# Optimization experiments

Measured on AMD Instinct MI355X. Metric: run time of the kernel, lower is better.

## Reference

```python
"""Hybrid decoder layer: differential attention and RG-LRU recurrence as parallel gated branches.

Post-norm DeepNorm trunk: x <- LayerNorm(alpha * x + M(x)), alpha = (2*DEPTH)^(1/4).
M(x): a single combined input projection whose columns are partitioned into
  [q | k | v | attn SiLU gate | rnn input | rnn SiLU gate | attn merge gate | rnn merge gate].
  Branch A: differential attention (8 heads, q1/q2/k1/k2 of dim 64, v of dim 128),
            partial rotary (theta 5e5) on the first 16 dims of every q/k sub-head,
            (softmax1 - lambda*softmax2) V, per-head RMSNorm * (1 - lambda_init), SiLU gate.
  Branch B: width-4 causal depthwise conv -> RG-LRU (block-diagonal r/i gates, c = 8), SiLU gate.
  Each branch is projected to D_MODEL, the two are merged with per-channel sigmoid gates
  computed from x, then one output projection.
Inputs: x (BATCH, SEQ, D_MODEL) float32 plus per-layer parameters (leading DEPTH axis).
Output: (BATCH, SEQ, D_MODEL).
"""
import math
import jax, jax.numpy as jnp
from jax import lax
import numpy as np

D_MODEL = 1024
BATCH = 8
SEQ = 4096
DEPTH = 1

ATTN_HEADS = 8
ATTN_HEAD_DIM = 64
ATTN_V_DIM = 2 * ATTN_HEAD_DIM
QK_WIDTH = ATTN_HEADS * 2 * ATTN_HEAD_DIM
ATTN_WIDTH = ATTN_HEADS * ATTN_V_DIM
ROPE_THETA = 500000.0
ROPE_DIM = ATTN_HEAD_DIM // 4
Q_BLOCK = 128
SUBLN_EPS = 1e-5
RNN_WIDTH = 1024
RNN_BLOCKS = 8
RNN_BLOCK_DIM = RNN_WIDTH // RNN_BLOCKS
CONV_WIDTH = 4
LRU_C = 8.0
LN_EPS = 1e-5

IN_WIDTHS = (QK_WIDTH, QK_WIDTH, ATTN_WIDTH, ATTN_WIDTH, RNN_WIDTH, RNN_WIDTH, D_MODEL, D_MODEL)
IN_WIDTH = sum(IN_WIDTHS)
IN_SPLITS = tuple(int(s) for s in np.cumsum(IN_WIDTHS)[:-1])


def _rope_partial(t, pos):
    inv = ROPE_THETA ** (-jnp.arange(0, ROPE_DIM, 2, dtype=jnp.float32) / ROPE_DIM)
    ang = pos.astype(jnp.float32)[:, None] * inv[None, :]
    cos = jnp.concatenate([jnp.cos(ang), jnp.cos(ang)], -1)[None, :, None, None, :]
    sin = jnp.concatenate([jnp.sin(ang), jnp.sin(ang)], -1)[None, :, None, None, :]
    tr, tp = t[..., :ROPE_DIM], t[..., ROPE_DIM:]
    half = ROPE_DIM // 2
    rot = jnp.concatenate([-tr[..., half:], tr[..., :half]], -1)
    tr = (tr.astype(jnp.float32) * cos + rot.astype(jnp.float32) * sin).astype(t.dtype)
    return jnp.concatenate([tr, tp], -1)


def _diff_attention(q, k, v, lam):
    B, S = q.shape[0], q.shape[1]
    nb = S // Q_BLOCK
    scale = ATTN_HEAD_DIM ** -0.5
    kh = jnp.transpose(k, (0, 2, 3, 1, 4))
    vh = jnp.transpose(v, (0, 2, 1, 3))
    qb = q.reshape(B, nb, Q_BLOCK, ATTN_HEADS, 2, ATTN_HEAD_DIM).transpose(1, 0, 3, 4, 2, 5)
    k_pos = jnp.arange(S)

    def block(args):
        qi, i = args
        s = jnp.einsum('bhmqd,bhmkd->bhmqk', qi, kh).astype(jnp.float32) * scale
        q_pos = i * Q_BLOCK + jnp.arange(Q_BLOCK)
        mask = k_pos[None, :] <= q_pos[:, None]
        p = jax.nn.softmax(jnp.where(mask, s, -jnp.inf), axis=-1)
        a = p[:, :, 0] - lam * p[:, :, 1]
        return jnp.einsum('bhqk,bhkv->bqhv', a.astype(vh.dtype), vh)

    out = lax.map(block, (qb, jnp.arange(nb)))
    return out.transpose(1, 0, 2, 3, 4).reshape(B, S, ATTN_HEADS, ATTN_V_DIM)


def _causal_conv(x, w, b):
    S = x.shape[1]
    xp = jnp.pad(x, ((0, 0), (CONV_WIDTH - 1, 0), (0, 0)))
    out = b
    for j in range(CONV_WIDTH):
        out = out + w[j] * xp[:, j:j + S]
    return out


def _rg_lru(x, w_a, b_a, w_x, b_x, lam_p):
    B, S, C = x.shape
    xb = x.reshape(B, S, RNN_BLOCKS, RNN_BLOCK_DIM)
    r = jax.nn.sigmoid((jnp.einsum('bsnc,ncd->bsnd', xb, w_a) + b_a).astype(jnp.float32)).reshape(B, S, C)
    i = jax.nn.sigmoid((jnp.einsum('bsnc,ncd->bsnd', xb, w_x) + b_x).astype(jnp.float32)).reshape(B, S, C)
    log_a = -LRU_C * r * jax.nn.softplus(-lam_p.astype(jnp.float32))
    a = jnp.exp(log_a)
    u = jnp.sqrt(-jnp.expm1(2.0 * log_a)) * i * x.astype(jnp.float32)

    def comb(left, right):
        a1, b1 = left
        a2, b2 = right
        return a1 * a2, a2 * b1 + b2

    _, h = lax.associative_scan(comb, (a, u), axis=1)
    return h.astype(x.dtype)


def setup_inputs(seed: int = 0) -> dict:
    key = jax.random.key(seed)
    ks = jax.random.split(key, 20)
    beta = (8.0 * DEPTH) ** -0.25
    nrm = lambda k, shape, s: jax.random.normal(k, shape, jnp.float32) * s
    x = jax.random.normal(ks[0], (BATCH, SEQ, D_MODEL), jnp.float32)
    w_in = nrm(ks[1], (DEPTH, D_MODEL, IN_WIDTH), D_MODEL ** -0.5)
    v0, v1 = IN_SPLITS[1], IN_SPLITS[2]
    w_in = w_in.at[:, :, v0:v1].multiply(beta)
    lam_q1 = nrm(ks[2], (DEPTH, ATTN_HEAD_DIM), 0.1)
    lam_k1 = nrm(ks[3], (DEPTH, ATTN_HEAD_DIM), 0.1)
    lam_q2 = nrm(ks[4], (DEPTH, ATTN_HEAD_DIM), 0.1)
    lam_k2 = nrm(ks[5], (DEPTH, ATTN_HEAD_DIM), 0.1)
    subln_g = 1.0 + nrm(ks[6], (DEPTH, ATTN_V_DIM), 0.02)
    conv_w = nrm(ks[7], (DEPTH, CONV_WIDTH, RNN_WIDTH), CONV_WIDTH ** -0.5)
    conv_b = nrm(ks[8], (DEPTH, RNN_WIDTH), 0.01)
    w_a = nrm(ks[9], (DEPTH, RNN_BLOCKS, RNN_BLOCK_DIM, RNN_BLOCK_DIM), RNN_BLOCK_DIM ** -0.5)
    b_a = nrm(ks[10], (DEPTH, RNN_BLOCKS, RNN_BLOCK_DIM), 0.01)
    w_x = nrm(ks[11], (DEPTH, RNN_BLOCKS, RNN_BLOCK_DIM, RNN_BLOCK_DIM), RNN_BLOCK_DIM ** -0.5)
    b_x = nrm(ks[12], (DEPTH, RNN_BLOCKS, RNN_BLOCK_DIM), 0.01)
    a_c = jax.random.uniform(ks[13], (DEPTH, RNN_WIDTH), jnp.float32, 0.9, 0.999)
    a0 = a_c ** (1.0 / LRU_C)
    lru_lambda = jnp.log(a0) - jnp.log1p(-a0)
    merge_b = nrm(ks[14], (DEPTH, 2 * D_MODEL), 0.01)
    w_attn_proj = nrm(ks[15], (DEPTH, ATTN_WIDTH, D_MODEL), ATTN_WIDTH ** -0.5 * beta)
    w_rnn_proj = nrm(ks[16], (DEPTH, RNN_WIDTH, D_MODEL), RNN_WIDTH ** -0.5 * beta)
    w_out = nrm(ks[17], (DEPTH, D_MODEL, D_MODEL), D_MODEL ** -0.5 * beta)
    ln_g = 1.0 + nrm(ks[18], (DEPTH, D_MODEL), 0.02)
    ln_b = nrm(ks[19], (DEPTH, D_MODEL), 0.01)
    return {"x": x, "w_in": w_in, "lam_q1": lam_q1, "lam_k1": lam_k1, "lam_q2": lam_q2,
            "lam_k2": lam_k2, "subln_g": subln_g, "conv_w": conv_w, "conv_b": conv_b,
            "w_a": w_a, "b_a": b_a, "w_x": w_x, "b_x": b_x, "lru_lambda": lru_lambda,
            "merge_b": merge_b, "w_attn_proj": w_attn_proj, "w_rnn_proj": w_rnn_proj,
            "w_out": w_out, "ln_g": ln_g, "ln_b": ln_b}


def reference(x, w_in, lam_q1, lam_k1, lam_q2, lam_k2, subln_g, conv_w, conv_b, w_a, b_a,
              w_x, b_x, lru_lambda, merge_b, w_attn_proj, w_rnn_proj, w_out, ln_g, ln_b):
    B, S, _ = x.shape
    pos = jnp.arange(S)
    alpha = (2.0 * DEPTH) ** 0.25
    for l in range(DEPTH):
        lambda_init = 0.8 - 0.6 * math.exp(-0.3 * l)
        proj = jnp.einsum('bsd,de->bse', x, w_in[l])
        q, k, v, g_att, x_rnn, g_rnn, m_att, m_rnn = jnp.split(proj, IN_SPLITS, axis=-1)

        q = _rope_partial(q.reshape(B, S, ATTN_HEADS, 2, ATTN_HEAD_DIM), pos)
        k = _rope_partial(k.reshape(B, S, ATTN_HEADS, 2, ATTN_HEAD_DIM), pos)
        v = v.reshape(B, S, ATTN_HEADS, ATTN_V_DIM)
        lam = (jnp.exp(jnp.sum(lam_q1[l].astype(jnp.float32) * lam_k1[l].astype(jnp.float32)))
               - jnp.exp(jnp.sum(lam_q2[l].astype(jnp.float32) * lam_k2[l].astype(jnp.float32)))
               + lambda_init)
        o = _diff_attention(q, k, v, lam).astype(jnp.float32)
        o = o * lax.rsqrt(jnp.mean(o * o, axis=-1, keepdims=True) + SUBLN_EPS)
        o = (o * subln_g[l].astype(jnp.float32) * (1.0 - lambda_init)).astype(x.dtype)
        o = o.reshape(B, S, ATTN_WIDTH) * jax.nn.silu(g_att)
        y_att = jnp.einsum('bse,ed->bsd', o, w_attn_proj[l])

        xc = _causal_conv(x_rnn, conv_w[l], conv_b[l])
        h = _rg_lru(xc, w_a[l], b_a[l], w_x[l], b_x[l], lru_lambda[l])
        y_rnn = jnp.einsum('bse,ed->bsd', h * jax.nn.silu(g_rnn), w_rnn_proj[l])

        gates = jax.nn.sigmoid(jnp.concatenate([m_att, m_rnn], -1) + merge_b[l])
        merged = gates[..., :D_MODEL] * y_att + gates[..., D_MODEL:] * y_rnn
        out = jnp.einsum('bsd,de->bse', merged, w_out[l])

        y = (alpha * x + out).astype(jnp.float32)
        mu = jnp.mean(y, axis=-1, keepdims=True)
        var = jnp.mean(jnp.square(y - mu), axis=-1, keepdims=True)
        y = (y - mu) * lax.rsqrt(var + LN_EPS) * ln_g[l].astype(jnp.float32) + ln_b[l].astype(jnp.float32)
        x = y.astype(x.dtype)
    return x
```

## Files before the change

### kernel.hip

```cpp
#include <hip/hip_runtime.h>
#include <cstdio>
#include <cstdint>
namespace pg8 {
#define PG8_LAS __attribute__((address_space(3)))
typedef unsigned short bf16_t;
typedef short bf16x8 __attribute__((ext_vector_type(8)));
typedef float f32x4 __attribute__((ext_vector_type(4)));
typedef unsigned u32x4 __attribute__((ext_vector_type(4)));
constexpr int BM = 256, BK = 64, HALF = 128, HTB = HALF * BK * 2  , STAGE_BYTES = 8 * HTB, NXCD = 8, WGM = 8;

__host__ __device__ __forceinline__ int lds_byte(int r, int c) { const int st = (r >> 4) * 2 + (c >> 5), rr = r & 15, cc = c & 31, ob = rr * 64 + cc * 2; return st * 1024 + (ob ^ (((ob >> 9) & 1) << 5)); }
__host__ __device__ __forceinline__ void stage_rc(int b, int& R, int& C) { const int st = b / 1024, sb = b % 1024, swz = sb ^ (((sb >> 9) & 1) << 5); R = (st >> 1) * 16 + swz / 64; C = (st & 1) * 32 + (swz % 64) / 2; }
__host__ __device__ __forceinline__ int perm32(int rho) { const int n = rho >> 4, i = rho & 15; return 8 * (i >> 2) + 4 * n + (i & 3); }

struct Unit { int pm, pn, seg; };
struct Gemm { const bf16_t* A; const bf16_t* Bt; int M, N, K; const bf16_t* A2; const bf16_t* Bt2; };

struct StaticOrder {
    int nM, nN, nwg, G, c;
    __host__ __device__ void init(int M, int N, int G_, int c_) { nM = M / BM; nN = N / BM; nwg = nM * nN; G = G_; c = c_; }
    __host__ __device__ bool next(int i, Unit& u) const {
        const long L = (long)i * G + c; if (L >= nwg) return false;
        int wgid = (int)L; { const int q = nwg / NXCD, r = nwg % NXCD, xcd = wgid % NXCD, off = wgid / NXCD; wgid = (xcd < r ? xcd * (q + 1) : r * (q + 1) + (xcd - r) * q) + off; }
        const int nig = WGM * nN, gid = wgid / nig, fm = gid * WGM, gsz = (nM - fm) < WGM ? (nM - fm) : WGM;
// ... 685 lines not shown
  #define GAPB(MF,X,B) do{ MF; X[B]=EX(X[B]); X[B+1]=EX(X[B+1]); X[B+2]=EX(X[B+2]); X[B+3]=EX(X[B+3]); PIN(X); SBAR(); }while(0)
  #define GAPB2(MF,X,B) do{ MF; X[B]=EX(X[B]); X[B+1]=EX(X[B+1]); PIN(X); SBAR(); }while(0)
  #define WFR(i) (bf16x8){wlo[i][0],wlo[i][1],wlo[i][2],wlo[i][3],whi[i][0],whi[i][1],whi[i][2],whi[i][3]}
  #define WRD(i) do{ wlo[i]=vtr(vp_+(8192+((i)>>2)*4096+((i)&3)*1024)); whi[i]=vtr(vp_+(8192+((i)>>2)*4096+((i)&3)*1024+512)); }while(0)
  #define VRD(i) do{ vlo[i]=vtr(vp_+(((i)>>2)*4096+((i)&3)*1024)); vhi[i]=vtr(vp_+(((i)>>2)*4096+((i)&3)*1024+512)); }while(0)
  #define KRD(G,j) do{ if(G){ kload2(kf,kp0+sl_next,j); SBAR(); } }while(0)
  #define STEP(C0,C1,P0,P1,t,GK,GV,GL) do{ SBAR(); \
    const lds_cptr vp_=vp0+2*sl_prev; \
    bf16x8 qa=QLD(0),qb=QLD(1); VRD(0); SBAR(); float sacc=(P0[0]+P0[1]); \
    GAPA(C0=__builtin_amdgcn_mfma_f32_32x32x16_bf16(kf[0],qa,f32x16{},0,0,0), P0[2],P0[3],P0[4],P0[5],     pw0[0]=PKW(P0,0), pw0[1]=PKW(P0,2), pw0); \
    VRD(4); SBAR(); GAPA(C1=__builtin_amdgcn_mfma_f32_32x32x16_bf16(kf[1],qa,f32x16{},0,0,0), P0[6],P0[7],P0[8],P0[9],     pw0[2]=PKW(P0,4), pw0[3]=PKW(P0,6), pw0); \
    qa=QLD(2); VRD(1); SBAR(); GAPA(C0=__builtin_amdgcn_mfma_f32_32x32x16_bf16(kf[2],qb,C0,0,0,0),   P0[10],P0[11],P0[12],P0[13], pw1[0]=PKW(P0,8), pw1[1]=PKW(P0,10), pw1); \
    VRD(5); SBAR(); GAPA(C1=__builtin_amdgcn_mfma_f32_32x32x16_bf16(kf[3],qb,C1,0,0,0),   P0[14],P0[15],P1[0],P1[1],   pw1[2]=PKW(P0,12),pw1[3]=PKW(P0,14), pw1); \
    qb=QLD(3); VRD(2); SBAR(); GAPA(C0=__builtin_amdgcn_mfma_f32_32x32x16_bf16(kf[4],qa,C0,0,0,0),   P1[2],P1[3],P1[4],P1[5],     pw2[0]=PKW(P1,0), pw2[1]=PKW(P1,2), pw2); \
    VRD(6); SBAR(); GAPA(C1=__builtin_amdgcn_mfma_f32_32x32x16_bf16(kf[5],qa,C1,0,0,0),   P1[6],P1[7],P1[8],P1[9],     pw2[2]=PKW(P1,4), pw2[3]=PKW(P1,6), pw2); \
    VRD(3); SBAR(); GAPA(C0=__builtin_amdgcn_mfma_f32_32x32x16_bf16(kf[6],qb,C0,0,0,0),   P1[10],P1[11],P1[12],P1[13], pw3[0]=PKW(P1,8), pw3[1]=PKW(P1,10), pw3); \
    VRD(7); SBAR(); GAPA(C1=__builtin_amdgcn_mfma_f32_32x32x16_bf16(kf[7],qb,C1,0,0,0),   P1[14],P1[15],0.f,0.f,       pw3[2]=PKW(P1,12),pw3[3]=PKW(P1,14), pw3); \
    l_reg+=sacc; \
    _Pragma("unroll") for(int r=0;r<16;++r){C0[r]-=mhat;C1[r]-=mhat;} \
    if(GK){DMA_K((t)+3,sl_cur);} if(GV){DMA_V((t)+1,sl_next);} \
    CMASK(C0,C1,t); \
    { float a=MX3(C0[0],C0[1],C1[0]),b=MX3(C0[2],C0[3],C1[1]); a=MX3(a,C1[2],C1[3]); \
      _Pragma("unroll") for(int r=4;r<16;r+=4){a=MX3(a,C0[r],C0[r+1]);b=MX3(b,C0[r+2],C0[r+3]);a=MX3(a,C1[r],C1[r+1]);b=MX3(b,C1[r+2],C1[r+3]);} \
      float rm=__builtin_fmaxf(a,b); { auto rr=__builtin_amdgcn_permlane32_swap(__float_as_uint(rm),__float_as_uint(rm),false,false); rm=__builtin_fmaxf(__uint_as_float(rr[0]),__uint_as_float(rr[1])); } \
      resc=false; \
      if(__builtin_expect(__any(rm>(float)THRL),0)){ const float dl=__builtin_fmaxf(rm,0.f); mhat+=dl; \
        _Pragma("unroll") for(int r=0;r<16;++r){C0[r]-=dl;C1[r]-=dl;} \
        const float f=__builtin_amdgcn_exp2f(-dl); l_reg*=f; if(hi==0)wsf[r32]=f; resc=true; } } \
    SBAR(); \
    GAPB2(o[0]=__builtin_amdgcn_mfma_f32_32x32x16_bf16(PAF(0),VFR(0),o[0],0,0,0), C0,0); \
    GAPB2(o[1]=__builtin_amdgcn_mfma_f32_32x32x16_bf16(PAF(0),VFR(4),o[1],0,0,0), C0,2); \
    KRD(GL,0); GAPB2(o[0]=__builtin_amdgcn_mfma_f32_32x32x16_bf16(PAF(1),VFR(1),o[0],0,0,0), C0,4); \
    KRD(GL,1); GAPB2(o[1]=__builtin_amdgcn_mfma_f32_32x32x16_bf16(PAF(1),VFR(5),o[1],0,0,0), C0,6); \
    KRD(GL,2); WRD(0); SBAR(); GAPB2(o[0]=__builtin_amdgcn_mfma_f32_32x32x16_bf16(PAF(2),VFR(2),o[0],0,0,0), C0,8); \
    KRD(GL,3); WRD(4); SBAR(); GAPB2(o[1]=__builtin_amdgcn_mfma_f32_32x32x16_bf16(PAF(2),VFR(6),o[1],0,0,0), C0,10); \
    WRD(1); SBAR(); GAPB2(o[0]=__builtin_amdgcn_mfma_f32_32x32x16_bf16(PAF(3),VFR(3),o[0],0,0,0), C0,12); \
    WRD(5); SBAR(); GAPB2(o[1]=__builtin_amdgcn_mfma_f32_32x32x16_bf16(PAF(3),VFR(7),o[1],0,0,0), C0,14); \
    WRD(2); SBAR(); GAPB2(o[2]=__builtin_amdgcn_mfma_f32_32x32x16_bf16(PAF(0),WFR(0),o[2],0,0,0), C1,0); \
    WRD(6); SBAR(); GAPB2(o[3]=__builtin_amdgcn_mfma_f32_32x32x16_bf16(PAF(0),WFR(4),o[3],0,0,0), C1,2); \
    WRD(3); SBAR(); GAPB2(o[2]=__builtin_amdgcn_mfma_f32_32x32x16_bf16(PAF(1),WFR(1),o[2],0,0,0), C1,4); \
    WRD(7); SBAR(); GAPB2(o[3]=__builtin_amdgcn_mfma_f32_32x32x16_bf16(PAF(1),WFR(5),o[3],0,0,0), C1,6); \
    GAPB2(o[2]=__builtin_amdgcn_mfma_f32_32x32x16_bf16(PAF(2),WFR(2),o[2],0,0,0), C1,8); \
    GAPB2(o[3]=__builtin_amdgcn_mfma_f32_32x32x16_bf16(PAF(2),WFR(6),o[3],0,0,0), C1,10); \
    GAPB2(o[2]=__builtin_amdgcn_mfma_f32_32x32x16_bf16(PAF(3),WFR(3),o[2],0,0,0), C1,12); \
    GAPB2(o[3]=__builtin_amdgcn_mfma_f32_32x32x16_bf16(PAF(3),WFR(7),o[3],0,0,0), C1,14); \
    }while(0)
  int t=1;
  #undef CMASK
  #define CMASK(P0,P1,t) do{}while(0)
  for(;t+5<NT;t+=2){
    STEP(pB0,pB1,pA0,pA1,t,true,true,true);     WAIT_BAR(3); RESC(); ROT();
    STEP(pA0,pA1,pB0,pB1,t+1,true,true,true);   WAIT_BAR(3); RESC(); ROT();
  }
  #undef CMASK
  #define CMASK(P0,P1,t) do{int jb_=(t)-(NT-4); if(jb_>=0)cmask(P0,P1,jb_,qrel,hi);}while(0)
  #define ENDW(tt) do{ if((tt)+3<NT){WAIT_BAR(3);} else if((tt)+2<NT){WAIT_BAR(2);} else {WAIT_BAR(0);} }while(0)
  for(;t+1<NT;t+=2){
    STEP(pB0,pB1,pA0,pA1,t,(t+3<NT),(t+1<NT),(t+1<NT));       ENDW(t);   RESC(); ROT();
    STEP(pA0,pA1,pB0,pB1,t+1,(t+4<NT),(t+2<NT),(t+2<NT));     ENDW(t+1); RESC(); ROT();
  }
  STEP(pB0,pB1,pA0,pA1,NT-1,false,false,false); RESC();
  { float sacc=pB0[0]+pB0[1]; _Pragma("unroll") for(int r=2;r<16;++r)sacc+=pB0[r]; _Pragma("unroll") for(int r=0;r<16;++r)sacc+=pB1[r]; l_reg+=sacc;
    pw0=(u32x4){PKW(pB0,0),PKW(pB0,2),PKW(pB0,4),PKW(pB0,6)};pw1=(u32x4){PKW(pB0,8),PKW(pB0,10),PKW(pB0,12),PKW(pB0,14)};pw2=(u32x4){PKW(pB1,0),PKW(pB1,2),PKW(pB1,4),PKW(pB1,6)};pw3=(u32x4){PKW(pB1,8),PKW(pB1,10),PKW(pB1,12),PKW(pB1,14)};
    SBAR(); pv(o,vb0+2*sl_cur,PAF(0),PAF(1),PAF(2),PAF(3)); pv(o+2,vb0+2*sl_cur+8192,PAF(0),PAF(1),PAF(2),PAF(3)); }
  #undef PKW
  #undef PAF
  #undef VFR
  #undef PIN
  #undef MX3
  #undef GAPA
  #undef GAPB
  #undef GAPB2
  #undef QLD
  #undef WFR
  #undef WRD
  #undef EX
  #undef VRD
  #undef KRD
  #undef STEP
  #undef ENDW
  {auto rr=__builtin_amdgcn_permlane32_swap(__float_as_uint(l_reg),__float_as_uint(l_reg),false,false);l_reg=__uint_as_float(rr[0])+__uint_as_float(rr[1]);}
  if(hi==0)wsf[32+r32]=l_reg;asm volatile("s_waitcnt lgkmcnt(0)":::"memory");
  #pragma unroll
  for(int r=0;r<16;++r){const float rl=__builtin_amdgcn_rcpf(wsf[32+crow(r,hi)]); o[0][r]*=rl;o[1][r]*=rl;o[2][r]*=rl;o[3][r]*=rl;}
  float*st=stash+(size_t)(wid*64)*64+lane;
  if(m==0){
    #pragma unroll
    for(int k=0;k<64;++k)st[k*64]=o[k>>4][k&15];
  }else{
    #pragma unroll
    for(int k=0;k<64;++k)o[k>>4][k&15]=st[k*64]-lam*o[k>>4][k&15];
    #pragma unroll
    for(int r=0;r<16;++r){
      float ss=o[0][r]*o[0][r]+o[1][r]*o[1][r]+o[2][r]*o[2][r]+o[3][r]*o[3][r];
      ss+=__shfl_xor(ss,1);ss+=__shfl_xor(ss,2);ss+=__shfl_xor(ss,4);ss+=__shfl_xor(ss,8);ss+=__shfl_xor(ss,16);
      const float rs=1.0f/sqrtf(ss*(1.0f/128.0f)+1e-5f);
      o[0][r]*=rs;o[1][r]*=rs;o[2][r]*=rs;o[3][r]*=rs;}
    float*stg=(float*)(shm+L2_OST)+wid*1024;
    bf16*Gw=GO+(rowbase+q0+wid*QBLK)*DM+h*128;
    #pragma unroll
    for(int d0=0;d0<4;++d0){
      #pragma unroll
      for(int r=0;r<16;++r)stg[crow(r,hi)*32+r32]=o[d0][r];
      asm volatile("s_waitcnt lgkmcnt(0)":::"memory");
      #pragma unroll
      for(int i=0;i<2;++i){const int row=i*16+(lane>>2),ch=lane&3; const float4 va=*(const float4*)(stg+row*32+ch*8), vb_=*(const float4*)(stg+row*32+ch*8+4);
        bf16*gp=Gw+(long)row*DM+d0*32+ch*8; const u32x4 gt=*(const u32x4*)gp;
        const float4 s0=*(const float4*)(subg+d0*32+ch*8), s1=*(const float4*)(subg+d0*32+ch*8+4);
        const float vv[8]={va.x,va.y,va.z,va.w,vb_.x,vb_.y,vb_.z,vb_.w}; const float sg[8]={s0.x,s0.y,s0.z,s0.w,s1.x,s1.y,s1.z,s1.w}; float rr_[8];
        #pragma unroll
        for(int e=0;e<4;++e){ const unsigned gw=gt[e]; const float g0=__uint_as_float(gw<<16), g1=__uint_as_float(gw&0xffff0000u);
          rr_[2*e]=vv[2*e]*sg[2*e]*0.8f*g0/(1.0f+__expf(-g0)); rr_[2*e+1]=vv[2*e+1]*sg[2*e+1]*0.8f*g1/(1.0f+__expf(-g1)); }
        u32x4 ov; ov[0]=cvtpk_s(rr_[0],rr_[1]); ov[1]=cvtpk_s(rr_[2],rr_[3]); ov[2]=cvtpk_s(rr_[4],rr_[5]); ov[3]=cvtpk_s(rr_[6],rr_[7]);
        *(u32x4*)gp=ov; }
      asm volatile("s_waitcnt lgkmcnt(0)":::"memory");
    }
  }
  asm volatile("s_waitcnt lgkmcnt(0)\n\ts_barrier":::"memory");
  #undef DMA_K
  #undef DMA_V
  #undef CMASK
  #undef START
  #undef RESC
  #undef ROT
}
#undef SBAR
#undef WAIT_BAR
}
#ifndef PG8_SP2
#define PG8_SP2 true
#endif
#ifndef PG8_ALIGN
#define PG8_ALIGN true
#endif
#ifndef ATTN_SIMPLE
#define ATTN_UNIT attn_unit3<8>
#else
#define ATTN_UNIT attn_unit2
#endif
#include <hip/hip_cooperative_groups.h>
namespace cg = cooperative_groups;
#define LAS __attribute__((address_space(3)))
#define GAS __attribute__((address_space(1)))
typedef unsigned short bf16;
typedef unsigned v4u __attribute__((ext_vector_type(4)));
typedef unsigned v2u __attribute__((ext_vector_type(2)));
typedef float f32x4 __attribute__((ext_vector_type(4)));
typedef short bf16x8 __attribute__((ext_vector_type(8)));
#define LDS_WAIT() asm volatile("s_waitcnt lgkmcnt(0)" ::: "memory")
constexpr int NWAVES = 8;
constexpr int BATCH = 8, SEQ = 4096, D = 1024, M = BATCH * SEQ, NPROJ = 8192;
constexpr float LN_EPS = 1e-5f;
constexpr size_t MiB = 1u << 20;
constexpr size_t WS_WIN = 2 * MiB, WS_WAP = 18 * MiB, WS_WRP = 20 * MiB, WS_WOUT = 22 * MiB, WS_ROPE = 24 * MiB;
constexpr size_t WS_S0 = 32 * MiB, SLOT = 64 * MiB;
constexpr size_t WS_STASH = 480 * MiB, WS_END = 512 * MiB;
constexpr int RING_BYTES = 131072, LDS_BYTES = 147456;
static_assert(attn_body::LDS_BYTES <= RING_BYTES && attn_body::LDS2_BYTES <= RING_BYTES && pg8::STAGE_BYTES <= RING_BYTES, "LDS map");

__device__ __forceinline__ unsigned f2bf(float f) { unsigned u = __builtin_bit_cast(unsigned, f); return (u + 0x7fffu + ((u >> 16) & 1u)) >> 16; }
__device__ __forceinline__ unsigned pk2(float lo, float hi) { return f2bf(lo) | (f2bf(hi) << 16); }
__device__ __forceinline__ float bfu(unsigned short h) { return __builtin_bit_cast(float, (unsigned)h << 16); }
__device__ __forceinline__ float wave_sum(float v) {
#pragma unroll
    for (int o = 1; o < 64; o <<= 1) v += __shfl_xor(v, o);
    return v;
}
__device__ __forceinline__ void p0_transpose_item(const float* W, int K, int N, bf16* WT, LAS float* scr, int item, int lane) {
    const int nblk = N / 32, kb = item / nblk, nb = item % nblk, k0 = 64 * kb, n0 = 32 * nb;
#pragma unroll 8
    for (int i = 0; i < 32; ++i) { const int kk = 2 * i + (lane >> 5); scr[kk * 33 + (lane & 31)] = W[(size_t)(k0 + kk) * N + n0 + (lane & 31)]; }
    LDS_WAIT(); asm volatile("" ::: "memory");
    const int c = lane & 7;
#pragma unroll
    for (int j = 0; j < 4; ++j) { const int n = (lane >> 3) + 8 * j; const LAS float* s = scr + (8 * c) * 33 + n;
        v4u o; o.x = pk2(s[0 * 33], s[1 * 33]); o.y = pk2(s[2 * 33], s[3 * 33]); o.z = pk2(s[4 * 33], s[5 * 33]); o.w = pk2(s[6 * 33], s[7 * 33]);
        *(GAS v4u*)(WT + (size_t)(n0 + n) * K + k0 + 8 * c) = o; }
    LDS_WAIT(); asm volatile("" ::: "memory");
}

struct Args { const float* in[20]; float* out; unsigned char* ws; };

__device__ __forceinline__ void p0_prologue(const float* x, const float* w_in, const float* w_ap, const float* w_rp, const float* w_out, bf16* Win_t, bf16* Wap_t, bf16* Wrp_t, bf16* Wout_t, bf16* XB, float* rope,
                                            LAS unsigned char* lds, int vcu, int G, int wave, int lane) {
    LAS float* scr = (LAS float*)(lds + wave * 16384);
    const int gw = vcu * NWAVES + wave, NGW = G * NWAVES;
    constexpr int I_IN = (D / 64) * (NPROJ / 32), I_SQ = (D / 64) * (D / 32);
    constexpr int NITEMS = I_IN + 3 * I_SQ;
    for (int it = gw; it < NITEMS; it += NGW) {
        int r = it;
        if (r < I_IN) { p0_transpose_item(w_in, D, NPROJ, Win_t, scr, r, lane); continue; } r -= I_IN;
        if (r < I_SQ) { p0_transpose_item(w_ap, D, D, Wap_t, scr, r, lane); continue; } r -= I_SQ;
        if (r < I_SQ) { p0_transpose_item(w_rp, D, D, Wrp_t, scr, r, lane); continue; } r -= I_SQ;
        p0_transpose_item(w_out, D, D, Wout_t, scr, r, lane);
    }
    for (int m = gw; m < M; m += NGW) {
        const GAS f32x4* xr = (const GAS f32x4*)(x + (size_t)m * D) + lane;
        GAS v2u* o8 = (GAS v2u*)(XB + (size_t)m * D) + lane;
#pragma unroll
        for (int j = 0; j < 4; ++j) { const f32x4 v = xr[64 * j]; v2u w; w.x = pk2(v.x, v.y); w.y = pk2(v.z, v.w); o8[64 * j] = w; }
    }
    for (int e = gw * 64 + lane; e < SEQ * 8; e += NGW * 64) {
        const int pos = e >> 3, j = e & 7;
        const float inv = j == 0 ? 1.0f : j == 1 ? 0.1939227432012558f : j == 2 ? 0.03760603070259094f : j == 3 ? 0.007292664609849453f : j == 4 ? 0.0014142135623842478f
                        : j == 5 ? 0.00027424818836152554f : j == 6 ? 5.318296098266728e-05f : 1.0313386155758053e-05f;
        const float angf = (float)pos * inv;
        const double a = (double)angf, kk = __builtin_rint(a * 0.15915494309189535), r = a - kk * 6.283185307179586;
        const double x2 = r * r; double ts = r, tc = 1.0, sn = r, cs = 1.0;
#pragma unroll
        for (int n = 1; n <= 14; ++n) { tc *= -x2 * (1.0 / (double)((2 * n - 1) * (2 * n))); cs += tc; ts *= -x2 * (1.0 / (double)((2 * n) * (2 * n + 1))); sn += ts; }
        rope[pos * 16 + j] = (float)cs; rope[pos * 16 + 8 + j] = (float)sn;
    }
}

constexpr int RN_A = 0, RN_XCF = 34816, RN_AL = 51200, RN_UL = 68096, RN_SP = 84992, RN_SH = 87040, RN_CARRY = 89088;
__device__ __forceinline__ void rnn_unit(int b, int n, int q, const bf16* XR, bf16* GH, bf16* HO, const float* conv_w, const float* conv_b, const float* w_a, const float* b_a, const float* w_x, const float* b_x,
                                         const float* lru_lambda, LAS unsigned char* lds) {
    int tid = threadIdx.x; asm volatile("" : "+v"(tid)); const int lane = tid & 63, wave = __builtin_amdgcn_readfirstlane(tid >> 6);
    const int d0 = q * 32, chb = n * 128;
    const int c8 = tid & 15, tg = tid >> 4;
    float cw[4][8], cb[8];
#pragma unroll
    for (int e = 0; e < 8; ++e) { cb[e] = conv_b[chb + c8 * 8 + e];
#pragma unroll
        for (int j = 0; j < 4; ++j) cw[j][e] = conv_w[j * 1024 + chb + c8 * 8 + e]; }
    const int fr = lane & 15, quad = lane >> 4;
    bf16x8 bfr[4][4];
#pragma unroll
    for (int nt = 0; nt < 4; ++nt) { const float* Wg = (nt < 2 ? w_a : w_x) + (size_t)n * 16384 + d0 + (nt & 1) * 16 + fr;
#pragma unroll
        for (int ks = 0; ks < 4; ++ks) { bf16x8 f;
#pragma unroll
            for (int j = 0; j < 8; ++j) f[j] = (short)f2bf(Wg[(size_t)(ks * 32 + quad * 8 + j) * 128]);
            bfr[nt][ks] = f; } }
    float ba[2], bx[2], sp[2];
#pragma unroll
    for (int h2 = 0; h2 < 2; ++h2) { const int ch = chb + d0 + h2 * 16 + fr; ba[h2] = b_a[ch]; bx[h2] = b_x[ch]; sp[h2] = log1pf(__expf(-lru_lambda[ch])); }
    const int dl = tid & 31, seg = tid >> 5;
    LAS unsigned char* A_l = lds + RN_A; LAS float* xcf = (LAS float*)(lds + RN_XCF); LAS float* aL = (LAS float*)(lds + RN_AL); LAS float* uL = (LAS float*)(lds + RN_UL);
    LAS float* sP = (LAS float*)(lds + RN_SP); LAS float* sH = (LAS float*)(lds + RN_SH); LAS float* carry = (LAS float*)(lds + RN_CARRY);
    if (tid < 64) carry[tid] = 0.f;
    const size_t rowbase = (size_t)b * SEQ;
    v4u raw[7];
#pragma unroll
    for (int i = 0; i < 7; ++i) { const int tp = tg * 4 - 3 + i; raw[i] = (v4u){0u, 0u, 0u, 0u}; if (tp >= 0) raw[i] = *(const GAS v4u*)(XR + (rowbase + tp) * 1024 + chb + c8 * 8); }
    for (int ck = 0; ck < SEQ / 128; ++ck) {
        const int t0 = ck * 128;
        {
            float xr[7][8];
#pragma unroll
            for (int i = 0; i < 7; ++i) { xr[i][0] = pg8::bf_lo(raw[i].x); xr[i][1] = pg8::bf_hi(raw[i].x); xr[i][2] = pg8::bf_lo(raw[i].y); xr[i][3] = pg8::bf_hi(raw[i].y);
                                          xr[i][4] = pg8::bf_lo(raw[i].z); xr[i][5] = pg8::bf_hi(raw[i].z); xr[i][6] = pg8::bf_lo(raw[i].w); xr[i][7] = pg8::bf_hi(raw[i].w); }
#pragma unroll
            for (int tl = 0; tl < 4; ++tl) { float xc[8];
#pragma unroll
                for (int e = 0; e < 8; ++e) { float v = cb[e];
#pragma unroll
                    for (int j = 0; j < 4; ++j) v += cw[j][e] * xr[tl + j][e];
                    xc[e] = v; }
                const int t = tg * 4 + tl;
                v4u w; w.x = pk2(xc[0], xc[1]); w.y = pk2(xc[2], xc[3]); w.z = pk2(xc[4], xc[5]); w.w = pk2(xc[6], xc[7]);
                *(LAS v4u*)(A_l + t * 272 + c8 * 16) = w;
                if ((c8 >> 2) == q) { LAS f32x4* xp = (LAS f32x4*)(xcf + t * 32 + (c8 & 3) * 8); xp[0] = (f32x4){xc[0], xc[1], xc[2], xc[3]}; xp[1] = (f32x4){xc[4], xc[5], xc[6], xc[7]}; }
            }
        }
        if (ck + 1 < SEQ / 128) {
#pragma unroll
            for (int i = 0; i < 7; ++i) { const int tp = t0 + 128 + tg * 4 - 3 + i; raw[i] = *(const GAS v4u*)(XR + (rowbase + tp) * 1024 + chb + c8 * 8); }
        }
        const size_t goff = (rowbase + t0 + seg * 8) * 1024 + chb + d0 + dl; const bf16* gp = GH + goff; bf16* hp = HO + goff;
        unsigned short gv[8];
#pragma unroll
        for (int i = 0; i < 8; ++i) gv[i] = gp[(size_t)i * 1024];
        __syncthreads();
        f32x4 acc[4];
#pragma unroll
        for (int nt = 0; nt < 4; ++nt) acc[nt] = (f32x4){0.f, 0.f, 0.f, 0.f};
#pragma unroll
        for (int ks = 0; ks < 4; ++ks) { const bf16x8 af = *(const LAS bf16x8*)(A_l + (wave * 16 + fr) * 272 + ks * 64 + quad * 16);
#pragma unroll
            for (int nt = 0; nt < 4; ++nt) acc[nt] = __builtin_amdgcn_mfma_f32_16x16x32_bf16(af, bfr[nt][ks], acc[nt], 0, 0, 0); }
#pragma unroll
        for (int h2 = 0; h2 < 2; ++h2)
#pragma unroll
            for (int j = 0; j < 4; ++j) { const int t = wave * 16 + quad * 4 + j, cl = h2 * 16 + fr;
                const float r = 1.f / (1.f + __expf(-(acc[h2][j] + ba[h2]))), ig = 1.f / (1.f + __expf(-(acc[2 + h2][j] + bx[h2])));
                const float la = -8.f * r * sp[h2], av = __expf(la), y = 2.f * la;
                const float em1 = y * (1.f + y * (0.5f + y * (1.f / 6.f + y * (1.f / 24.f + y * (1.f / 120.f + y * (1.f / 720.f + y * (1.f / 5040.f)))))));
                const float uv = sqrtf(-em1) * ig * xcf[t * 32 + cl];
                aL[t * 33 + cl] = av; uL[t * 33 + cl] = uv; }
        __syncthreads();
        float as_[8], us_[8]; float P = 1.f, H = 0.f;
#pragma unroll
        for (int i = 0; i < 8; ++i) { as_[i] = aL[(seg * 8 + i) * 33 + dl]; us_[i] = uL[(seg * 8 + i) * 33 + dl]; H = as_[i] * H + us_[i]; P *= as_[i]; }
        sP[seg * 32 + dl] = P; sH[seg * 32 + dl] = H;
        __syncthreads();
        float h = carry[(ck & 1) * 32 + dl];
        for (int s = 0; s < seg; ++s) h = sP[s * 32 + dl] * h + sH[s * 32 + dl];
#pragma unroll
        for (int i = 0; i < 8; ++i) { h = as_[i] * h + us_[i]; const float g = bfu(gv[i]); hp[(size_t)i * 1024] = (bf16)f2bf(h * g / (1.f + __expf(-g))); }
        if (seg == 15) carry[((ck + 1) & 1) * 32 + dl] = h;
        __syncthreads();
    }
}

__device__ __forceinline__ void ln_row_inplace(float* row, const float* g, const float* bta, int lane) {
    GAS f32x4* xr = (GAS f32x4*)row + lane;
    f32x4 v[4]; float s = 0.f;
#pragma unroll
    for (int j = 0; j < 4; ++j) { v[j] = xr[64 * j]; s += (v[j].x + v[j].y) + (v[j].z + v[j].w); }
    const float mean = wave_sum(s) * (1.f / D); float s2 = 0.f;
#pragma unroll
    for (int j = 0; j < 4; ++j) { v[j] = v[j] - mean; s2 += (v[j].x * v[j].x + v[j].y * v[j].y) + (v[j].z * v[j].z + v[j].w * v[j].w); }
    const float rstd = 1.f / sqrtf(wave_sum(s2) * (1.f / D) + LN_EPS);
#pragma unroll
    for (int j = 0; j < 4; ++j) { const f32x4 gg = *((const GAS f32x4*)g + lane + 64 * j), bb = *((const GAS f32x4*)bta + lane + 64 * j); xr[64 * j] = v[j] * rstd * gg + bb; }
}

__global__ void __launch_bounds__(NWAVES * 64, 2) fwd_megakernel(Args args) {
    extern __shared__ __attribute__((aligned(16))) unsigned char lds[];
    cg::grid_group grid = cg::this_grid();
    LAS unsigned char* L = (LAS unsigned char*)lds;
    const int tid = threadIdx.x, lane = tid & 63, wave = __builtin_amdgcn_readfirstlane(tid >> 6);
    const int G = gridDim.x; const int bx = blockIdx.x; const int vcu = (G % 8 == 0) ? (bx % 8) * (G / 8) + bx / 8 : bx;
    unsigned char* ws = args.ws;
    const float* x = args.in[0];
    bf16* Win_t = (bf16*)(ws + WS_WIN); bf16* Wap_t = (bf16*)(ws + WS_WAP); bf16* Wrp_t = (bf16*)(ws + WS_WRP); bf16* Wout_t = (bf16*)(ws + WS_WOUT); float* rope = (float*)(ws + WS_ROPE);
    bf16* S0 = (bf16*)(ws + WS_S0);
    bf16* S1 = (bf16*)(ws + WS_S0 + 1 * SLOT);
    bf16* S2 = (bf16*)(ws + WS_S0 + 2 * SLOT);
    bf16* S3 = (bf16*)(ws + WS_S0 + 3 * SLOT);
    bf16* S4 = (bf16*)(ws + WS_S0 + 4 * SLOT);
    bf16* S5 = (bf16*)(ws + WS_S0 + 5 * SLOT);
    bf16* S6 = (bf16*)(ws + WS_S0 + 6 * SLOT);
    bf16* D0 = (bf16*)args.out;
    bf16* D1 = D0 + (size_t)M * D;
    float* stash = (float*)(ws + WS_STASH) + (size_t)bx * 32768;

    p0_prologue(x, args.in[1], args.in[15], args.in[16], args.in[17], Win_t, Wap_t, Wrp_t, Wout_t, D0, rope, L, vcu, G, wave, lane);
    grid.sync();
    {
        pg8::Gemm g{D0, Win_t, M, NPROJ, D, nullptr, nullptr}; pg8::StaticOrder S; S.init(M, NPROJ, G, bx);
        pg8::EpiProj E{S0, S1, S2, S3, S4, S5, S6, D1, rope, attn_body::C2, SEQ - 1};
        pg8::gemm_phase<pg8::EpiProj, pg8::StaticOrder, PG8_ALIGN, PG8_SP2>(L, g, S, E);
#ifdef PROBE_P1X2
        __syncthreads();
        pg8::gemm_phase<pg8::EpiProj, pg8::StaticOrder, PG8_ALIGN, PG8_SP2>(L, g, S, E);
#endif
    }
    grid.sync();
#ifndef NO_RNN
#ifdef PROBE_RNN2
    for (int u = vcu; u < 256; u += G)
        rnn_unit(u >> 5, (u >> 2) & 7, u & 3, S4, S5, D0, args.in[7], args.in[8], args.in[9], args.in[10], args.in[11], args.in[12], args.in[13], L);
#endif
    for (int u = vcu; u < 256; u += G)
        rnn_unit(u >> 5, (u >> 2) & 7, u & 3, S4, S5, S5, args.in[7], args.in[8], args.in[9], args.in[10], args.in[11], args.in[12], args.in[13], L);
#endif
#ifndef NO_ATT
    {
        const float l1 = wave_sum(args.in[2][lane] * args.in[3][lane]), l2 = wave_sum(args.in[4][lane] * args.in[5][lane]);
        const float lam = __builtin_bit_cast(float, __builtin_amdgcn_readfirstlane(__builtin_bit_cast(int, __expf(l1) - __expf(l2) + 0.2f)));
        for (int u = vcu; u < 1024; u += G) {
            const int w = u & 255, i = u >> 8, bh = w >> 2, s = w & 3;
            const int qb = (i == 0) ? s : (i == 1) ? 7 - s : (i == 2) ? 8 + s : 15 - s;
#ifdef ATTN_4PASS
            for (int p = 0; p < 4; ++p)
                attn_body::attn_unit<8>(bh >> 3, bh & 7, qb, p, lam, (const attn_body::bf16*)S0, (const attn_body::bf16*)S1, (const attn_body::bf16*)S2, (attn_body::bf16*)S3, args.in[6], stash, (char*)lds);
#else
            for (int p = 0; p < 2; ++p)
                attn_body::ATTN_UNIT(bh >> 3, bh & 7, qb, p, lam, (const attn_body::bf16*)S0, (const attn_body::bf16*)S1, (const attn_body::bf16*)S2, (attn_body::bf16*)S3, args.in[6], stash, (char*)lds);
#endif
        }
    }
#endif
    grid.sync();
    {
        pg8::Gemm g{S3, Wap_t, M, D, D, S5, Wrp_t}; pg8::DualOrder S; S.init(M, D, G, bx);
        pg8::EpiMerge E{S6, D1, args.in[14], S0};
        pg8::gemm_phase<pg8::EpiMerge, pg8::DualOrder, PG8_ALIGN, PG8_SP2>(L, g, S, E);
    }
    grid.sync();
    {
        pg8::Gemm g{S0, Wout_t, M, D, D, nullptr, nullptr}; pg8::StaticOrder S; S.init(M, D, G, bx);
        pg8::EpiResF32 E{x, args.out, 1.189207115002721f};
        pg8::gemm_phase<pg8::EpiResF32, pg8::StaticOrder, PG8_ALIGN, PG8_SP2>(L, g, S, E);
    }
    grid.sync();
    { int t4 = threadIdx.x; asm volatile("" : "+v"(t4)); const int lane4 = t4 & 63, wave4 = __builtin_amdgcn_readfirstlane(t4 >> 6);
    for (int m = vcu * NWAVES + wave4; m < M; m += G * NWAVES) ln_row_inplace(args.out + (size_t)m * D, args.in[18], args.in[19], lane4); }
}

extern "C" void kernel_launch(void* const* d_in, const int* in_sizes, int n_in, void* d_out, int out_size, void* d_ws, size_t ws_size, hipStream_t stream) {
    static int grid = 0;
    if (grid == 0) {
        if (n_in != 20 || in_sizes[0] != M * D || out_size != M * D || ws_size < WS_END) { fprintf(stderr, "kernel_launch: unexpected shapes (n_in %d, in0 %d, out %d, ws %zu); nothing launched\n", n_in, n_in > 0 ? in_sizes[0] : -1, out_size, ws_size); grid = -1; return; }
        int dev = 0, cus = 0, per_cu = 0;
        if (hipGetDevice(&dev) != hipSuccess || hipDeviceGetAttribute(&cus, hipDeviceAttributeMultiprocessorCount, dev) != hipSuccess) { grid = -1; return; }
        if (hipFuncSetAttribute((const void*)fwd_megakernel, hipFuncAttributeMaxDynamicSharedMemorySize, LDS_BYTES) != hipSuccess) { fprintf(stderr, "kernel_launch: hipFuncSetAttribute failed\n"); grid = -1; return; }
        if (hipOccupancyMaxActiveBlocksPerMultiprocessor(&per_cu, (const void*)fwd_megakernel, NWAVES * 64, LDS_BYTES) != hipSuccess || per_cu < 1) { fprintf(stderr, "kernel_launch: occupancy query says %d\n", per_cu); per_cu = 1; }
        (void)hipGetLastError();
        grid = cus;
    }
    if (grid < 0) return;
    Args a{};
    for (int i = 0; i < 20; ++i) a.in[i] = (const float*)d_in[i];
    a.out = (float*)d_out; a.ws = (unsigned char*)d_ws;
    void* kargs[] = {&a};
    const hipError_t e = hipLaunchCooperativeKernel((const void*)fwd_megakernel, dim3(grid), dim3(NWAVES * 64), kargs, LDS_BYTES, stream);
    if (e != hipSuccess) fprintf(stderr, "kernel_launch: cooperative launch failed: %s (grid %d)\n", hipGetErrorString(e), grid);
}
```

Before: 1.709 ms.

## Replace cooperative grid syncs with hierarchical per-XCD atomic barrier

Adds a custom two-level barrier that counts workgroups per XCD and then across XCDs using agent-scope atomics, and uses it in place of four of the five cooperative grid.sync calls. Control words in the workspace are zeroed with a memset before each launch. The aim is to cut the cost of global barrier round trips between phases. In exchange it adds an extra memset launch, spin loops with a timeout escape, and a risk of subtle memory-ordering bugs. Several probe macros for timing experiments are also added but are off by default.

```diff
diff --git a/kernel.hip b/kernel.hip
--- a/kernel.hip
+++ b/kernel.hip
@@ -861,6 +861,7 @@
 constexpr int BATCH = 8, SEQ = 4096, D = 1024, M = BATCH * SEQ, NPROJ = 8192;
 constexpr float LN_EPS = 1e-5f;
 constexpr size_t MiB = 1u << 20;
+constexpr size_t WS_CTL = 0, CTL_ZERO_BYTES = 65536;
 constexpr size_t WS_WIN = 2 * MiB, WS_WAP = 18 * MiB, WS_WRP = 20 * MiB, WS_WOUT = 22 * MiB, WS_ROPE = 24 * MiB;
 constexpr size_t WS_S0 = 32 * MiB, SLOT = 64 * MiB;
 constexpr size_t WS_STASH = 480 * MiB, WS_END = 512 * MiB;
@@ -887,6 +888,75 @@
         *(GAS v4u*)(WT + (size_t)(n0 + n) * K + k0 + 8 * c) = o; }
     LDS_WAIT(); asm volatile("" ::: "memory");
 }
+
+#define XB_TMO      128
+#define XB_XCNT(j)  (256  + 64 * (j))
+#define XB_XSUB(j)  (1280 + 64 * (j))
+#define XB_XGEN(j)  (2304 + 64 * (j))
+#define XB_TOP      3328
+#define XB_TOPGEN   3392
+#define XCD_BAR_WORDS 3456
+#define XB_SPIN_CAP (1u << 18)
+
+__device__ __forceinline__ unsigned xb_ld(unsigned* p)              { return __hip_atomic_load(p, __ATOMIC_RELAXED, __HIP_MEMORY_SCOPE_AGENT); }
+__device__ __forceinline__ unsigned xb_add(unsigned* p, unsigned v) { return __hip_atomic_fetch_add(p, v, __ATOMIC_RELAXED, __HIP_MEMORY_SCOPE_AGENT); }
+__device__ __forceinline__ unsigned xb_xcc_id() { return (unsigned)__builtin_amdgcn_s_getreg((3 << 11) | 20) & 0xFu; }
+#define XB_SPIN(cond, bar) do { unsigned _sp = 0; while (cond) { __builtin_amdgcn_s_sleep(1); \
+    if ((++_sp & 255u) == 0u) { if (xb_ld(&(bar)[XB_TMO])) break; if (_sp > XB_SPIN_CAP) { atomicAdd(&(bar)[XB_TMO], 1u); break; } } } } while (0)
+
+struct XcdBarrier {
+    unsigned* bar; unsigned x;
+    volatile LAS unsigned* st;
+};
+
+__device__ __forceinline__ XcdBarrier xcd_barrier_post(unsigned* bar, volatile LAS unsigned* st) {
+    XcdBarrier b; b.bar = bar; b.x = xb_xcc_id(); b.st = st;
+    if (threadIdx.x == 0) (void)xb_add(&bar[XB_XCNT(b.x)], 1u);
+    return b;
+}
+__device__ __forceinline__ void xcd_barrier_complete(unsigned* bar, unsigned x, unsigned& nloc, unsigned& nx) {
+    const unsigned G = gridDim.x * gridDim.y * gridDim.z;
+    unsigned sum, cnt, mine, sp = 0u;
+    for (;;) {
+        sum = 0u; cnt = 0u; mine = 0u;
+#pragma unroll
+        for (unsigned j = 0; j < 16; ++j) { const unsigned c = xb_ld(&bar[XB_XCNT(j)]); sum += c; cnt += (c > 0u) ? 1u : 0u; mine = (j == x) ? c : mine; }
+        if (sum == G) break;
+        __builtin_amdgcn_s_sleep(1);
+        if ((++sp & 255u) == 0u) { if (xb_ld(&bar[XB_TMO])) break; if (sp > XB_SPIN_CAP) { atomicAdd(&bar[XB_TMO], 1u); break; } }
+    }
+    nloc = mine > 0u ? mine : 1u; nx = cnt > 0u ? cnt : 1u;
+}
+
+__device__ __forceinline__ void xcd_barrier(const XcdBarrier& b) {
+    asm volatile("s_waitcnt vmcnt(0)" ::: "memory");
+    __syncthreads();
+    if (threadIdx.x == 0) {
+        unsigned* bar = b.bar;
+        __builtin_amdgcn_s_waitcnt(0);
+        unsigned nloc = b.st[0], nx = b.st[1];
+        if (nloc == 0u) { xcd_barrier_complete(bar, b.x, nloc, nx); b.st[0] = nloc; b.st[1] = nx; }
+        const unsigned old = xb_add(&bar[XB_XSUB(b.x)], 1u);
+        const unsigned gen = old / nloc;
+        if (old + 1u == (gen + 1u) * nloc) {
+            __builtin_amdgcn_fence(__ATOMIC_RELEASE, "agent");
+            asm volatile("s_waitcnt vmcnt(0)" ::: "memory");
+            const unsigned og = xb_add(&bar[XB_TOP], 1u);
+            const unsigned tg = og / nx;
+            if (og + 1u == (tg + 1u) * nx) xb_add(&bar[XB_TOPGEN], 1u);
+            else XB_SPIN(xb_ld(&bar[XB_TOPGEN]) == tg, bar);
+            __builtin_amdgcn_fence(__ATOMIC_ACQUIRE, "agent");
+            xb_add(&bar[XB_XGEN(b.x)], 1u);
+            asm volatile("s_waitcnt vmcnt(0)" ::: "memory");
+        } else {
+            XB_SPIN(xb_ld(&bar[XB_XGEN(b.x)]) == gen, bar);
+            __builtin_amdgcn_fence(__ATOMIC_ACQUIRE, "agent");
+            asm volatile("s_waitcnt vmcnt(0)" ::: "memory");
+        }
+    }
+    __syncthreads();
+}
+
 
 struct Args { const float* in[20]; float* out; unsigned char* ws; };
 
@@ -1034,6 +1104,11 @@
     const int G = gridDim.x; const int bx = blockIdx.x; const int vcu = (G % 8 == 0) ? (bx % 8) * (G / 8) + bx / 8 : bx;
     unsigned char* ws = args.ws;
     const float* x = args.in[0];
+    volatile LAS unsigned* MISC = (volatile LAS unsigned*)(L + RING_BYTES + 320);
+    if (tid < 32) MISC[tid] = 0u;
+    __syncthreads();
+    XcdBarrier xbar = xcd_barrier_post((unsigned*)(ws + WS_CTL) + 4096, MISC + 8);
+
     bf16* Win_t = (bf16*)(ws + WS_WIN); bf16* Wap_t = (bf16*)(ws + WS_WAP); bf16* Wrp_t = (bf16*)(ws + WS_WRP); bf16* Wout_t = (bf16*)(ws + WS_WOUT); float* rope = (float*)(ws + WS_ROPE);
     bf16* S0 = (bf16*)(ws + WS_S0);
     bf16* S1 = (bf16*)(ws + WS_S0 + 1 * SLOT);
@@ -1048,6 +1123,9 @@
 
     p0_prologue(x, args.in[1], args.in[15], args.in[16], args.in[17], Win_t, Wap_t, Wrp_t, Wout_t, D0, rope, L, vcu, G, wave, lane);
     grid.sync();
+#ifdef PROBE_SYNC
+    grid.sync(); grid.sync(); grid.sync(); grid.sync();
+#endif
     {
         pg8::Gemm g{D0, Win_t, M, NPROJ, D, nullptr, nullptr}; pg8::StaticOrder S; S.init(M, NPROJ, G, bx);
         pg8::EpiProj E{S0, S1, S2, S3, S4, S5, S6, D1, rope, attn_body::C2, SEQ - 1};
@@ -1057,7 +1135,7 @@
         pg8::gemm_phase<pg8::EpiProj, pg8::StaticOrder, PG8_ALIGN, PG8_SP2>(L, g, S, E);
 #endif
     }
-    grid.sync();
+    xcd_barrier(xbar);
 #ifndef NO_RNN
 #ifdef PROBE_RNN2
     for (int u = vcu; u < 256; u += G)
@@ -1077,25 +1155,38 @@
             for (int p = 0; p < 4; ++p)
                 attn_body::attn_unit<8>(bh >> 3, bh & 7, qb, p, lam, (const attn_body::bf16*)S0, (const attn_body::bf16*)S1, (const attn_body::bf16*)S2, (attn_body::bf16*)S3, args.in[6], stash, (char*)lds);
 #else
+#ifdef PROBE_ATT
+            for (int p = -1; p < 2; ++p)
+                attn_body::ATTN_UNIT(bh >> 3, bh & 7, qb, p < 0 ? 0 : p, lam, (const attn_body::bf16*)S0, (const attn_body::bf16*)S1, (const attn_body::bf16*)S2, (attn_body::bf16*)S3, args.in[6], stash, (char*)lds);
+#else
             for (int p = 0; p < 2; ++p)
                 attn_body::ATTN_UNIT(bh >> 3, bh & 7, qb, p, lam, (const attn_body::bf16*)S0, (const attn_body::bf16*)S1, (const attn_body::bf16*)S2, (attn_body::bf16*)S3, args.in[6], stash, (char*)lds);
 #endif
+#endif
         }
     }
 #endif
-    grid.sync();
+    xcd_barrier(xbar);
     {
         pg8::Gemm g{S3, Wap_t, M, D, D, S5, Wrp_t}; pg8::DualOrder S; S.init(M, D, G, bx);
         pg8::EpiMerge E{S6, D1, args.in[14], S0};
         pg8::gemm_phase<pg8::EpiMerge, pg8::DualOrder, PG8_ALIGN, PG8_SP2>(L, g, S, E);
-    }
-    grid.sync();
+#ifdef PROBE_P3A
+        __syncthreads();
+        pg8::gemm_phase<pg8::EpiMerge, pg8::DualOrder, PG8_ALIGN, PG8_SP2>(L, g, S, E);
+#endif
+    }
+    xcd_barrier(xbar);
     {
         pg8::Gemm g{S0, Wout_t, M, D, D, nullptr, nullptr}; pg8::StaticOrder S; S.init(M, D, G, bx);
         pg8::EpiResF32 E{x, args.out, 1.189207115002721f};
         pg8::gemm_phase<pg8::EpiResF32, pg8::StaticOrder, PG8_ALIGN, PG8_SP2>(L, g, S, E);
-    }
-    grid.sync();
+#ifdef PROBE_P3B
+        __syncthreads();
+        pg8::gemm_phase<pg8::EpiResF32, pg8::StaticOrder, PG8_ALIGN, PG8_SP2>(L, g, S, E);
+#endif
+    }
+    xcd_barrier(xbar);
     { int t4 = threadIdx.x; asm volatile("" : "+v"(t4)); const int lane4 = t4 & 63, wave4 = __builtin_amdgcn_readfirstlane(t4 >> 6);
     for (int m = vcu * NWAVES + wave4; m < M; m += G * NWAVES) ln_row_inplace(args.out + (size_t)m * D, args.in[18], args.in[19], lane4); }
 }
@@ -1112,6 +1203,7 @@
         grid = cus;
     }
     if (grid < 0) return;
+    if (hipMemsetAsync((char*)d_ws + WS_CTL, 0, CTL_ZERO_BYTES, stream) != hipSuccess) { fprintf(stderr, "kernel_launch: hipMemsetAsync failed\n"); return; }
     Args a{};
     for (int i = 0; i < 20; ++i) a.in[i] = (const float*)d_in[i];
     a.out = (float*)d_out; a.ws = (unsigned char*)d_ws;
```

After: 1.615 ms. 5.5% less time.
